# Performance work log

Measured on AMD Instinct MI355X. Metric: run time of the kernel, lower is better.

Reference implementation:

```python
import jax, jax.numpy as jnp
from jax import lax
import numpy as np

D_MODEL = 1024
BATCH = 4
SEQ = 4096
DEPTH = 2

GRID_W = 64
CTX_LEN = 256
HEAD_DIM = 64
ROPE_BASE = 10000.0
EPS = 1e-6
NEG = -1e30
A_Q_HEADS = D_MODEL // (2 * HEAD_DIM)
A_KV_HEADS = 2
WINDOW = 128
BLOCK = 128
B_DV = 128
B_DK = 64
B_HEADS = D_MODEL // (2 * B_DV)
GATE_RANK = 16
GATE_TAU = 16.0
GLA_CHUNK = 64
C_HEADS = D_MODEL // HEAD_DIM
NA_ROWS = 8
NA_COLS = 16
NA_QCOLS = 16
NA_KCOLS = 32
D_FF = -(-8 * D_MODEL // (3 * 256)) * 256

A_Q = A_Q_HEADS * HEAD_DIM
A_KV = A_KV_HEADS * HEAD_DIM
B_QK = B_HEADS * B_DK
B_V = B_HEADS * B_DV
AB_SIZES = (A_Q, A_KV, A_KV, B_QK, B_QK, B_V, B_V, GATE_RANK, GATE_RANK)
AB_SPLITS = [int(s) for s in np.cumsum(AB_SIZES)[:-1]]
AB_IN = int(sum(AB_SIZES))
AB_OUT = A_Q + B_V
N_EVEN = (DEPTH + 1) // 2
N_ODD = DEPTH // 2


def rms_norm(x, g):
    xf = x.astype(jnp.float32)
    y = xf * lax.rsqrt(jnp.mean(xf * xf, axis=-1, keepdims=True) + EPS)
    return (y * g.astype(jnp.float32)).astype(x.dtype)


def to_heads(t, n):
    b, s, _ = t.shape
    return t.reshape(b, s, n, -1).transpose(0, 2, 1, 3)


def from_heads(t):
    b, n, s, d = t.shape
    return t.transpose(0, 2, 1, 3).reshape(b, s, n * d)


def axial_angles(T):
    nf = HEAD_DIM // 4
    inv = ROPE_BASE ** (-jnp.arange(nf, dtype=jnp.float32) / nf)
    t = jnp.arange(T)
    row = (t // GRID_W).astype(jnp.float32)
    col = (t % GRID_W).astype(jnp.float32)
    return row[:, None] * inv[None, :], col[:, None] * inv[None, :]


def rope_2d(t, ang_r, ang_c):
    half = t.shape[-1] // 2
    def rot(u, ang):
        u1, u2 = jnp.split(u, 2, axis=-1)
        cos = jnp.cos(ang).astype(u.dtype)
        sin = jnp.sin(ang).astype(u.dtype)
        return jnp.concatenate([u1 * cos - u2 * sin, u2 * cos + u1 * sin], axis=-1)
    return jnp.concatenate([rot(t[..., :half], ang_r), rot(t[..., half:], ang_c)], axis=-1)


def window_attention(q, k, v, qc, kc, vc, sink, need_ctx):
    b, hq, T, dh = q.shape
    hkv = k.shape[1]
    g = hq // hkv
    nb = T // BLOCK
    scale = dh ** -0.5
    qb = q.reshape(b, hkv, g, nb, BLOCK, dh)

    def band(t):
        tp = jnp.pad(t, ((0, 0), (0, 0), (BLOCK, BLOCK), (0, 0))).reshape(b, hkv, nb + 2, BLOCK, dh)
        return jnp.concatenate([tp[:, :, :-2], tp[:, :, 1:-1], tp[:, :, 2:]], axis=3)

    kb, vb = band(k), band(v)
    s_loc = jnp.einsum('bhgnqd,bhnkd->bhgnqk', qb, kb).astype(jnp.float32) * scale
    qpos = jnp.arange(nb)[:, None] * BLOCK + jnp.arange(BLOCK)[None, :]
    kpos = (jnp.arange(nb)[:, None] - 1) * BLOCK + jnp.arange(3 * BLOCK)[None, :]
    valid = ((jnp.abs(qpos[:, :, None] - kpos[:, None, :]) <= WINDOW)
             & (kpos >= 0)[:, None, :] & (kpos < T)[:, None, :])
    s_loc = jnp.where(valid, s_loc, NEG)
    s_ctx = jnp.einsum('bhgnqd,bhld->bhgnql', qb, kc).astype(jnp.float32) * scale
    sink_f = sink.astype(jnp.float32).reshape(1, hkv, g, 1, 1, 1)
    sink_l = jnp.broadcast_to(sink_f, s_loc.shape[:-1] + (1,))
    p = jax.nn.softmax(jnp.concatenate([s_loc, s_ctx, sink_l], axis=-1), axis=-1)
    nk = 3 * BLOCK
    L = kc.shape[2]
    o = (jnp.einsum('bhgnqk,bhnkd->bhgnqd', p[..., :nk].astype(v.dtype), vb)
         + jnp.einsum('bhgnql,bhld->bhgnqd', p[..., nk:nk + L].astype(v.dtype), vc))
    o = o.reshape(b, hq, T, dh)
    oc = None
    if need_ctx:
        qcb = qc.reshape(b, hkv, g, L, dh)
        sc = jnp.einsum('bhgqd,bhkd->bhgqk', qcb, kc).astype(jnp.float32) * scale
        sink_c = jnp.broadcast_to(sink.astype(jnp.float32).reshape(1, hkv, g, 1, 1), sc.shape[:-1] + (1,))
        pc = jax.nn.softmax(jnp.concatenate([sc, sink_c], axis=-1), axis=-1)
        oc = jnp.einsum('bhgqk,bhkd->bhgqd', pc[..., :L].astype(vc.dtype), vc).reshape(b, hq, L, dh)
    return o, oc


def gla_chunked(q, k, v, log_a, s0):
    b, h, T, dk = q.shape
    dv = v.shape[-1]
    n = T // GLA_CHUNK
    r = lambda t: t.reshape(b, h, n, GLA_CHUNK, t.shape[-1])
    q, k, v, la = r(q), r(k), r(v), r(log_a)
    cum = jnp.cumsum(la, axis=3)
    cum_last = cum[:, :, :, -1:, :]
    qg = q * jnp.exp(cum)
    kg = k * jnp.exp(-cum)
    kd = k * jnp.exp(cum_last - cum)
    causal = jnp.tril(jnp.ones((GLA_CHUNK, GLA_CHUNK), dtype=bool))
    att = jnp.where(causal, jnp.einsum('bhncd,bhnsd->bhncs', qg, kg), 0.0)
    o = jnp.einsum('bhncs,bhnsv->bhncv', att, v)
    ds = jnp.einsum('bhncd,bhncv->bhndv', kd, v)
    decay = jnp.exp(cum_last[:, :, :, 0, :])

    def step(s, inp):
        dcy, d = inp
        return dcy[..., None] * s + d, s

    s_fin, s_in = lax.scan(step, s0, (jnp.moveaxis(decay, 2, 0), jnp.moveaxis(ds, 2, 0)))
    s_in = jnp.moveaxis(s_in, 0, 2)
    o = o + jnp.einsum('bhncd,bhndv->bhncv', qg, s_in)
    return o.reshape(b, h, T, dv), s_fin


def gla_final_state(k, v, log_a):
    cum = jnp.cumsum(log_a, axis=2)
    kd = k * jnp.exp(cum[:, :, -1:, :] - cum)
    return jnp.einsum('bhtd,bhtv->bhdv', kd, v)


def bidir_gla(q, k, v, lf, lb, qc, kc, vc, lfc, lbc, need_ctx):
    flip = lambda t: t[:, :, ::-1]
    b, h, _, dk = q.shape
    dv = v.shape[-1]
    oc = None
    if need_ctx:
        zero = jnp.zeros((b, h, dk, dv), jnp.float32)
        oc_f, sc_f = gla_chunked(qc, kc, vc, lfc, zero)
        oc_b, sc_b = gla_chunked(flip(qc), flip(kc), flip(vc), flip(lbc), zero)
        oc = oc_f + flip(oc_b)
    else:
        sc_f = gla_final_state(kc, vc, lfc)
        sc_b = gla_final_state(flip(kc), flip(vc), flip(lbc))
    o_f, _ = gla_chunked(q, k, v, lf, sc_f)
    o_b, _ = gla_chunked(flip(q), flip(k), flip(v), flip(lb), sc_b)
    return o_f + flip(o_b), oc


def parallel_window_gla(hl, hc, w_in, w_out, sink, gf_w, gf_b, gb_w, gb_b, norm_g, ang_r, ang_c, need_ctx):
    def project(h):
        aq, ak, av, bq, bk, bv, bo, rf, rb = jnp.split(h @ w_in, AB_SPLITS, axis=-1)
        log_f = jax.nn.log_sigmoid((rf @ gf_w + gf_b).astype(jnp.float32)) / GATE_TAU
        log_b = jax.nn.log_sigmoid((rb @ gb_w + gb_b).astype(jnp.float32)) / GATE_TAU
        a = (to_heads(aq, A_Q_HEADS), to_heads(ak, A_KV_HEADS), to_heads(av, A_KV_HEADS))
        g = (to_heads(bq, B_HEADS).astype(jnp.float32) * B_DK ** -0.5,
             to_heads(bk, B_HEADS).astype(jnp.float32),
             to_heads(bv, B_HEADS).astype(jnp.float32),
             to_heads(log_f, B_HEADS), to_heads(log_b, B_HEADS))
        return a, g, bo

    (aq, ak, av), (bq, bk, bv, lf, lb), bo = project(hl)
    (aqc, akc, avc), (bqc, bkc, bvc, lfc, lbc), boc = project(hc)
    aq = rope_2d(aq, ang_r, ang_c)
    ak = rope_2d(ak, ang_r, ang_c)
    oa, oac = window_attention(aq, ak, av, aqc, akc, avc, sink, need_ctx)
    ob, obc = bidir_gla(bq, bk, bv, lf, lb, bqc, bkc, bvc, lfc, lbc, need_ctx)

    def gla_out(o, og):
        o = o * lax.rsqrt(jnp.mean(o * o, axis=-1, keepdims=True) + EPS)
        o = o * norm_g.astype(jnp.float32).reshape(B_HEADS, 1, B_DV)
        return from_heads(o).astype(og.dtype) * jax.nn.silu(og)

    yl = jnp.concatenate([from_heads(oa), gla_out(ob, bo)], axis=-1) @ w_out
    yc = None
    if need_ctx:
        yc = jnp.concatenate([from_heads(oac), gla_out(obc, boc)], axis=-1) @ w_out
    return yl, yc


def neighbourhood_attention(q, k, v, kc, vc, rel_bias):
    b, h, T, dh = q.shape
    rows = T // GRID_W
    kh = min(NA_ROWS, rows)
    scale = dh ** -0.5
    n_seg = GRID_W // NA_QCOLS
    kg = k.reshape(b, h, rows, GRID_W, dh)
    vg = v.reshape(b, h, rows, GRID_W, dh)
    qcol = np.arange(GRID_W).reshape(n_seg, NA_QCOLS)
    cs = np.clip(qcol - NA_COLS // 2, 0, GRID_W - NA_COLS)
    seg_start = np.clip(np.arange(n_seg) * NA_QCOLS - NA_COLS // 2, 0, GRID_W - NA_KCOLS)
    keycol = seg_start[:, None] + np.arange(NA_KCOLS)[None, :]
    col_ok = (keycol[:, None, :] >= cs[:, :, None]) & (keycol[:, None, :] < cs[:, :, None] + NA_COLS)
    col_off = np.clip(keycol[:, None, :] - qcol[:, :, None] + NA_COLS - 1, 0, 2 * NA_COLS - 2)
    bias_cols = rel_bias.astype(jnp.float32)[:, :, col_off]
    col_ok = jnp.asarray(col_ok)[:, :, None, :]

    def row_block(args):
        r, q_row = args
        rs = jnp.clip(r - kh // 2, 0, rows - kh)
        k_seg = lax.dynamic_slice_in_dim(kg, rs, kh, axis=2)[:, :, :, keycol]
        v_seg = lax.dynamic_slice_in_dim(vg, rs, kh, axis=2)[:, :, :, keycol]
        q_seg = q_row.reshape(b, h, n_seg, NA_QCOLS, dh)
        s = jnp.einsum('bhjqd,bhrjkd->bhjqrk', q_seg, k_seg).astype(jnp.float32) * scale
        row_off = rs + jnp.arange(kh) - r + NA_ROWS - 1
        bias = bias_cols[:, row_off].transpose(0, 2, 3, 1, 4)
        s = jnp.where(col_ok, s + bias[None], NEG)
        s_loc = s.reshape(b, h, n_seg, NA_QCOLS, kh * NA_KCOLS)
        s_ctx = jnp.einsum('bhjqd,bhld->bhjql', q_seg, kc).astype(jnp.float32) * scale
        p = jax.nn.softmax(jnp.concatenate([s_loc, s_ctx], axis=-1), axis=-1)
        nloc = kh * NA_KCOLS
        p_loc = p[..., :nloc].reshape(b, h, n_seg, NA_QCOLS, kh, NA_KCOLS).astype(v.dtype)
        o = (jnp.einsum('bhjqrk,bhrjkd->bhjqd', p_loc, v_seg)
             + jnp.einsum('bhjql,bhld->bhjqd', p[..., nloc:].astype(vc.dtype), vc))
        return o.reshape(b, h, GRID_W, dh)

    q_rows = jnp.moveaxis(q.reshape(b, h, rows, GRID_W, dh), 2, 0)
    out = lax.map(row_block, (jnp.arange(rows), q_rows))
    return jnp.moveaxis(out, 0, 2).reshape(b, h, T, dh)


def neighbourhood_mixer(hl, hc, w_in, w_out, rel_bias, need_ctx):
    q, k, v = [to_heads(t, C_HEADS) for t in jnp.split(hl @ w_in, 3, axis=-1)]
    qc, kc, vc = [to_heads(t, C_HEADS) for t in jnp.split(hc @ w_in, 3, axis=-1)]
    yl = from_heads(neighbourhood_attention(q, k, v, kc, vc, rel_bias)) @ w_out
    yc = None
    if need_ctx:
        sc = jnp.einsum('bhqd,bhkd->bhqk', qc, kc).astype(jnp.float32) * HEAD_DIM ** -0.5
        pc = jax.nn.softmax(sc, axis=-1).astype(vc.dtype)
        yc = from_heads(jnp.einsum('bhqk,bhkd->bhqd', pc, vc)) @ w_out
    return yl, yc
# ... rest of the reference not shown
```

## Files before the change

kernel.hip:

```cpp
#include <hip/hip_runtime.h>
#include <hip/hip_cooperative_groups.h>
#include <cstdio>
#include <cstdint>
namespace cg = cooperative_groups;
namespace pg8 {
#define PG8_LAS __attribute__((address_space(3)))
typedef unsigned short bf16_t;
typedef short bf16x8 __attribute__((ext_vector_type(8)));
typedef float f32x4 __attribute__((ext_vector_type(4)));
typedef unsigned u32x4 __attribute__((ext_vector_type(4)));
constexpr int BM = 256, BK = 64, HALF = 128, HTB = HALF * BK * 2  , STAGE_BYTES = 8 * HTB, NXCD = 8, WGM = 8;

__host__ __device__ __forceinline__ int lds_byte(int r, int c) { const int st = (r >> 4) * 2 + (c >> 5), rr = r & 15, cc = c & 31, ob = rr * 64 + cc * 2; return st * 1024 + (ob ^ (((ob >> 9) & 1) << 5)); }
__host__ __device__ __forceinline__ void stage_rc(int b, int& R, int& C) { const int st = b / 1024, sb = b % 1024, swz = sb ^ (((sb >> 9) & 1) << 5); R = (st >> 1) * 16 + swz / 64; C = (st & 1) * 32 + (swz % 64) / 2; }
__host__ __device__ __forceinline__ int perm32(int rho) { const int n = rho >> 4, i = rho & 15; return 8 * (i >> 2) + 4 * n + (i & 3); }

struct Unit { int pm, pn; };
struct Gemm { const bf16_t* A; const bf16_t* Bt; int M, N, K, Kext; };

struct StaticOrder {
    int nM, nN, nwg, G, c;
    __host__ __device__ void init(int M, int N, int G_, int c_) { nM = M / BM; nN = N / BM; nwg = nM * nN; G = G_; c = c_; }
    __host__ __device__ bool next(int i, Unit& u) const {
        const long L = (long)i * G + c; if (L >= nwg) return false;
// ... 167 lines not shown
    nloc = mine > 0u ? mine : 1u; nx = cnt > 0u ? cnt : 1u;
}

__device__ __forceinline__ void xcd_barrier(const XcdBarrier& b) {
    asm volatile("s_waitcnt vmcnt(0)" ::: "memory");
    __syncthreads();
    if (threadIdx.x == 0) {
        unsigned* bar = b.bar;
        __builtin_amdgcn_s_waitcnt(0);
        unsigned nloc = b.st[0], nx = b.st[1];
        if (nloc == 0u) { xcd_barrier_complete(bar, b.x, nloc, nx); b.st[0] = nloc; b.st[1] = nx; }
        const unsigned old = xb_add(&bar[XB_XSUB(b.x)], 1u);
        const unsigned gen = old / nloc;
        if (old + 1u == (gen + 1u) * nloc) {
            __builtin_amdgcn_fence(__ATOMIC_RELEASE, "agent");
            asm volatile("s_waitcnt vmcnt(0)" ::: "memory");
            const unsigned og = xb_add(&bar[XB_TOP], 1u);
            const unsigned tg = og / nx;
            if (og + 1u == (tg + 1u) * nx) xb_add(&bar[XB_TOPGEN], 1u);
            else XB_SPIN(xb_ld(&bar[XB_TOPGEN]) == tg, bar);
            __builtin_amdgcn_fence(__ATOMIC_ACQUIRE, "agent");
            xb_add(&bar[XB_XGEN(b.x)], 1u);
            asm volatile("s_waitcnt vmcnt(0)" ::: "memory");
        } else {
            XB_SPIN(xb_ld(&bar[XB_XGEN(b.x)]) == gen, bar);
            __builtin_amdgcn_fence(__ATOMIC_ACQUIRE, "agent");
            asm volatile("s_waitcnt vmcnt(0)" ::: "memory");
        }
    }
    __syncthreads();
}

#define DI __device__ __forceinline__
#define LAS __attribute__((address_space(3)))
typedef unsigned short bf16;
typedef short bf16x8 __attribute__((ext_vector_type(8)));
typedef float f32x4 __attribute__((ext_vector_type(4)));
typedef unsigned u32x4 __attribute__((ext_vector_type(4)));
typedef unsigned u32x2 __attribute__((ext_vector_type(2)));

#ifndef COOP
#define COOP 1
#endif

constexpr int D = 1024, NBATCH = 4, SEQ = 4096, CTXL = 256, NLAT = NBATCH * SEQ, NCTX = NBATCH * CTXL, MT = NLAT + NCTX;
constexpr int FF = 2816, KEYS = SEQ + CTXL;
constexpr int LDP0 = 2560, LDP1 = 3072;
constexpr int C_AQ = 0, C_AK = 512, C_AV = 640, C_BQ = 768, C_BK = 1024, C_BV = 1280, C_BO = 1792, C_RF = 2304, C_RB = 2320;
constexpr float LOG2E = 1.4426950408889634f, EPS = 1e-6f;
constexpr int NCHUNK = 68;

constexpr size_t MiB = 1u << 20;
constexpr size_t WS_CTL = 0, WS_MOD = 1 * MiB, WS_XC = 2 * MiB, WS_WABI = 6 * MiB, WS_WABO = 11 * MiB, WS_WFI = 13 * MiB, WS_WFO = 35 * MiB, WS_WNI = 46 * MiB, WS_WNO = 52 * MiB;
constexpr size_t WS_HO = 54 * MiB, WS_YF = 88 * MiB, WS_P = 122 * MiB, WS_STC = 224 * MiB, WS_DEC = 228 * MiB, WS_END = 246 * MiB;
constexpr size_t WS_CUM0 = 207 * MiB, WS_CUM1 = 229 * MiB;
constexpr size_t WS_PART = 224 * MiB;
constexpr int LDS_BYTES = 147456;
constexpr int NWAVES = 8, NTHR = 512;

DI float bf2f(unsigned short h) { return __uint_as_float(((unsigned)h) << 16); }
DI unsigned pk2(float lo, float hi) { return pg8::cvt_pk_bf16(lo, hi); }
DI float wave_sum(float v) {
#pragma unroll
    for (int o = 1; o < 64; o <<= 1) v += __shfl_xor(v, o);
    return v;
}
DI float fast_exp2(float x) { return __builtin_amdgcn_exp2f(x); }
DI float silu_f(float g) { return g * __builtin_amdgcn_rcpf(1.0f + __expf(-g)); }
DI void unpack8(const bf16x8 v, float (&o)[8]) {
#pragma unroll
    for (int i = 0; i < 8; ++i) o[i] = bf2f((unsigned short)v[i]);
}
DI bf16x8 pack8(const float (&p)[8]) {
    u32x4 w; w.x = pk2(p[0], p[1]); w.y = pk2(p[2], p[3]); w.z = pk2(p[4], p[5]); w.w = pk2(p[6], p[7]);
    return __builtin_bit_cast(bf16x8, w);
}
#define MFMA16(a, b, c) __builtin_amdgcn_mfma_f32_16x16x32_bf16((a), (b), (c), 0, 0, 0)

struct EpiStore {
    static constexpr bool PERM = true, AFTER_DRAIN = false;
    bf16* O; int ldc;
    DI void operator()(const pg8::f32x4 (&acc)[2][2][4][2], const pg8::Unit& u, int wr, int wc, int fr, int fq) const {
        const int row0 = u.pm * 256 + wr * 64 + fr, col0 = u.pn * 256 + wc * 32 + 8 * fq;
#pragma unroll
        for (int ai = 0; ai < 2; ++ai)
#pragma unroll
            for (int m = 0; m < 4; ++m) { bf16* rowp = O + (size_t)(row0 + ai * 128 + m * 16) * ldc + col0;
#pragma unroll
                for (int bj = 0; bj < 2; ++bj) { const pg8::f32x4 v0 = acc[ai][bj][m][0], v1 = acc[ai][bj][m][1];
                    u32x4 w; w.x = pk2(v0[0], v0[1]); w.y = pk2(v0[2], v0[3]); w.z = pk2(v1[0], v1[1]); w.w = pk2(v1[2], v1[3]);
                    *(u32x4*)(rowp + bj * 128) = w; } }
    }
};
struct EpiSwiglu {
    static constexpr bool PERM = true, AFTER_DRAIN = false;
    bf16* O; int ldc;
    DI void operator()(const pg8::f32x4 (&acc)[2][2][4][2], const pg8::Unit& u, int wr, int wc, int fr, int fq) const {
        const int row0 = u.pm * 256 + wr * 64 + fr, col0 = u.pn * 128 + wc * 32 + 8 * fq;
#pragma unroll
        for (int ai = 0; ai < 2; ++ai)
#pragma unroll
            for (int m = 0; m < 4; ++m) { bf16* rowp = O + (size_t)(row0 + ai * 128 + m * 16) * ldc + col0;
                const pg8::f32x4 g0 = acc[ai][0][m][0], g1 = acc[ai][0][m][1], u0 = acc[ai][1][m][0], u1 = acc[ai][1][m][1];
                u32x4 w; w.x = pk2(silu_f(g0[0]) * u0[0], silu_f(g0[1]) * u0[1]); w.y = pk2(silu_f(g0[2]) * u0[2], silu_f(g0[3]) * u0[3]);
                w.z = pk2(silu_f(g1[0]) * u1[0], silu_f(g1[1]) * u1[1]); w.w = pk2(silu_f(g1[2]) * u1[2], silu_f(g1[3]) * u1[3]);
                *(u32x4*)rowp = w; }
    }
};

struct OneUnit {
    int pm, pn; bool has;
    DI bool next(int i, pg8::Unit& u) const { if (i != 0 || !has) return false; u.pm = pm; u.pn = pn; return true; }
    DI void a_ready(const pg8::Unit&) const {}
    DI void done(const pg8::Unit&) const {}
// ... 140 lines not shown
DI float xsum_quads(float x) {
    unsigned u = __float_as_uint(x);
    auto r = __builtin_amdgcn_permlane16_swap(u, u, false, false);
    u = __float_as_uint(__uint_as_float(r[0]) + __uint_as_float(r[1]));
    auto r2 = __builtin_amdgcn_permlane32_swap(u, u, false, false);
    return __uint_as_float(r2[0]) + __uint_as_float(r2[1]);
}
struct KVFrag { bf16x8 kf[2][2]; bf16x8 vf[4]; };
DI void kv_load(KVFrag& f, const bf16* kp, int kld, const bf16* vp, int vld, int fr, int fq) {
#pragma unroll
    for (int h = 0; h < 2; ++h)
#pragma unroll
        for (int ks = 0; ks < 2; ++ks) f.kf[h][ks] = *(const bf16x8*)(kp + (size_t)((fr >> 2) * 8 + h * 4 + (fr & 3)) * kld + ks * 32 + fq * 8);
#pragma unroll
    for (int nt = 0; nt < 4; ++nt) f.vf[nt] = *(const bf16x8*)(vp + (size_t)(nt * 16 + fr) * vld + fq * 8);
}
template <int MODE>
DI void attn_one(f32x4 (&o)[4], float& mrun, float& lrun, const bf16x8 (&qf)[2], const KVFrag& f, float sc2, int d0, unsigned okmask, const float (&bias)[8]) {
    f32x4 s0 = {0.f, 0.f, 0.f, 0.f}, s1 = {0.f, 0.f, 0.f, 0.f};
    s0 = MFMA16(f.kf[0][0], qf[0], s0); s0 = MFMA16(f.kf[0][1], qf[1], s0);
    s1 = MFMA16(f.kf[1][0], qf[0], s1); s1 = MFMA16(f.kf[1][1], qf[1], s1);
    float sv[8] = {s0[0], s0[1], s0[2], s0[3], s1[0], s1[1], s1[2], s1[3]};
    float mx = -1e30f;
#pragma unroll
    for (int i = 0; i < 8; ++i) {
        float t = sv[i] * sc2;
        if (MODE == 1) { const int dd = d0 - i; t = (dd >= -128 && dd <= 128) ? t : -1e30f; }
        if (MODE == 2) { t = ((okmask >> i) & 1u) ? t + bias[i] : -1e30f; }
        sv[i] = t; mx = fmaxf(mx, t);
    }
    mx = xmax_quads(mx);
    {
        const float mn = fmaxf(mrun, mx), alpha = fast_exp2(mrun - mn);
        lrun *= alpha; mrun = mn;
#pragma unroll
        for (int nt = 0; nt < 4; ++nt) o[nt] = o[nt] * alpha;
    }
    float p[8], ps = 0.f;
#pragma unroll
    for (int i = 0; i < 8; ++i) { p[i] = fast_exp2(sv[i] - mrun); ps += p[i]; }
    lrun += xsum_quads(ps);
    const bf16x8 pf = pack8(p);
#pragma unroll
    for (int nt = 0; nt < 4; ++nt) o[nt] = MFMA16(f.vf[nt], pf, o[nt]);
}
DI void attn_store1(const f32x4 (&o)[4], float lrun, bf16* op, int fq) {
    const float inv = 1.0f / lrun;
#pragma unroll
    for (int nt = 0; nt < 4; ++nt) { u32x2 w; w.x = pk2(o[nt][0] * inv, o[nt][1] * inv); w.y = pk2(o[nt][2] * inv, o[nt][3] * inv);
        *(u32x2*)(op + nt * 16 + fq * 4) = w; }
}

DI void window_attn_tile(const Args& a, int wt, int lane) {
    const bf16* P = (const bf16*)(a.ws + WS_P); const bf16* VtA = (const bf16*)(a.ws + WS_YF); bf16* O = (bf16*)(a.ws + WS_HO);
    const int fr = lane & 15, fq = lane >> 4;
    const bool isctx = wt >= 2048;
    int b, kvh, q0; size_t qrow;
    if (!isctx) { b = wt >> 9; kvh = (wt >> 8) & 1; q0 = (wt & 255) * 16; qrow = (size_t)b * SEQ + q0 + fr; }
    else { const int ct = wt - 2048; b = ct >> 5; kvh = (ct >> 4) & 1; q0 = (ct & 15) * 16; qrow = (size_t)NLAT + b * CTXL + q0 + fr; }
    bf16x8 qf[4][2]; f32x4 o[4][4]; float mrun[4], lrun[4];
#pragma unroll
    for (int g = 0; g < 4; ++g) {
#pragma unroll
        for (int ks = 0; ks < 2; ++ks) qf[g][ks] = *(const bf16x8*)(P + qrow * LDP0 + C_AQ + (kvh * 4 + g) * 64 + ks * 32 + fq * 8);
#pragma unroll
        for (int nt = 0; nt < 4; ++nt) o[g][nt] = (f32x4){0.f, 0.f, 0.f, 0.f};
        mrun[g] = a.in[I_SINK][kvh * 4 + g] * LOG2E; lrun[g] = 1.0f;
    }
    const float sc2 = 0.125f * LOG2E;
    const float nob[8] = {0.f, 0.f, 0.f, 0.f, 0.f, 0.f, 0.f, 0.f};
    const bf16* vbase = VtA + (size_t)((b * 2 + kvh) * 64) * KEYS;
    const bf16* kctx = P + (size_t)(NLAT + b * CTXL) * LDP0 + C_AK + kvh * 64;
    const bf16* kloc = P + (size_t)(b * SEQ) * LDP0 + C_AK + kvh * 64;
    const int tlo = (q0 - 128 > 0 ? q0 - 128 : 0) & ~31, thi = (q0 + 16 + 128 < SEQ) ? q0 + 16 + 128 : SEQ;
    const int ntile = isctx ? 8 : 8 + (thi - tlo + 31) / 32;
#define WIN_LOAD(F, t) do { const int t_ = (t); const int k0_ = t_ < 8 ? t_ * 32 : tlo + (t_ - 8) * 32; \
        kv_load(F, (t_ < 8 ? kctx : kloc) + (size_t)k0_ * LDP0, LDP0, vbase + (t_ < 8 ? SEQ : 0) + k0_, KEYS, fr, fq); } while (0)
#define WIN_PROC(F, t) do { const int t_ = (t); const int d0_ = t_ < 8 ? 0 : q0 + fr - (tlo + (t_ - 8) * 32) - fq * 8; \
        _Pragma("unroll") for (int g = 0; g < 4; ++g) attn_one<1>(o[g], mrun[g], lrun[g], qf[g], F, sc2, d0_, 0u, nob); } while (0)
    KVFrag A, B;
    WIN_LOAD(A, 0);
    for (int t = 0; t < ntile; t += 2) {
        WIN_LOAD(B, (t + 1 < ntile ? t + 1 : ntile - 1));
        WIN_PROC(A, t);
        WIN_LOAD(A, (t + 2 < ntile ? t + 2 : ntile - 1));
        if (t + 1 < ntile) WIN_PROC(B, t + 1);
    }
#undef WIN_LOAD
#undef WIN_PROC
#pragma unroll
    for (int g = 0; g < 4; ++g) attn_store1(o[g], lrun[g], O + qrow * D + (kvh * 4 + g) * 64, fq);
}

template <int NR>
DI void na_attn_group(const Args& a, int gid, int lane, LAS float* btab  ) {
    const bf16* P = (const bf16*)(a.ws + WS_P); const bf16* VtC = (const bf16*)(a.ws + WS_YF); bf16* O = (bf16*)(a.ws + WS_HO);
    const int fr = lane & 15, fq = lane >> 4;
    constexpr int NRG = 64 / NR; const int j = gid & 3, r0 = ((gid >> 2) % NRG) * NR, h = ((gid >> 2) / NRG) & 15, b = (gid >> 2) / (NRG * 16);
    { const float* relb = a.in[I_RELB] + h * 465;
      for (int i = lane; i < 465; i += 64) btab[i] = relb[i] * LOG2E;
      asm volatile("s_waitcnt vmcnt(0) lgkmcnt(0)" ::: "memory"); }
    bf16x8 qf[NR][2]; f32x4 o[NR][4]; float mrun[NR], lrun[NR];
#pragma unroll
    for (int qi = 0; qi < NR; ++qi) { const size_t qrow = (size_t)b * SEQ + (r0 + qi) * 64 + j * 16 + fr;
#pragma unroll
        for (int ks = 0; ks < 2; ++ks) qf[qi][ks] = *(const bf16x8*)(P + qrow * LDP1 + h * 64 + ks * 32 + fq * 8);
#pragma unroll
// ... 99 lines not shown
#pragma unroll
        for (int qi = 0; qi < 2; ++qi) attn_one<0>(o[qi], mrun[qi], lrun[qi], qf[qi], F, sc2, 0, 0u, nob); }
    int seg_start[2], cbase[2]; unsigned okmask[2];
#pragma unroll
    for (int qi = 0; qi < 2; ++qi) { const int j = jb + qi; seg_start[qi] = j == 0 ? 0 : (j == 1 ? 8 : (j == 2 ? 24 : 32));
        const int qcol = j * 16 + fr; const int cs = qcol - 8 < 0 ? 0 : (qcol - 8 > 48 ? 48 : qcol - 8);
        unsigned m = 0u;
#pragma unroll
        for (int i = 0; i < 8; ++i) { const int keycol = seg_start[qi] + fq * 8 + i; if (keycol >= cs && keycol < cs + 16) m |= 1u << i; }
        okmask[qi] = m; cbase[qi] = seg_start[qi] + fq * 8 - qcol + 15; }
    const int rsq = qr - 4 < 0 ? 0 : (qr - 4 > 56 ? 56 : qr - 4);
    for (int t = 0; t < nloc; ++t) {
        const int R = rsa + t, cur = t & 1;
        u32x4 kreg = {0u, 0u, 0u, 0u}, vreg = {0u, 0u, 0u, 0u};
        if (t + 1 < nloc) { kreg = *(const u32x4*)(kglob + (size_t)((R + 1) * 64 + srow) * LDP1 + sch); vreg = *(const u32x4*)(vglob + (size_t)((R + 1) * 64 + srow) * LDP1 + sch); }
        if (R >= rsq && R < rsq + 8) {
            const LAS float* rb = bt + (R - qr + 7) * 31;
#pragma unroll
            for (int qi = 0; qi < 2; ++qi) { KVFrag F; kv_load_lds(F, KR + cur * 4608 + seg_start[qi] * 72, VR + cur * 4608 + seg_start[qi] * 72, fr, fq);
                float bias[8];
#pragma unroll
                for (int e = 0; e < 8; ++e) { int co = cbase[qi] + e; co = co < 0 ? 0 : (co > 30 ? 30 : co); bias[e] = rb[co]; }
                attn_one<2>(o[qi], mrun[qi], lrun[qi], qf[qi], F, sc2, 0, okmask[qi], bias); }
        }
        if (t + 1 < nloc) { *(LAS u32x4*)(KR + (cur ^ 1) * 4608 + srow * 72 + sch) = kreg; *(LAS u32x4*)(VR + (cur ^ 1) * 4608 + srow * 72 + sch) = vreg; }
        __syncthreads();
    }
#pragma unroll
    for (int qi = 0; qi < 2; ++qi) attn_store1(o[qi], lrun[qi], O + ((size_t)b * SEQ + qr * 64 + (jb + qi) * 16 + fr) * D + h * 64, fq);
}

DI void vt_unit(const bf16* P, int ldp, int vcol, int nh, bf16* Vt, int unit, LAS unsigned char* scr, int lane) {
    const int kb = unit % 68, bh = unit / 68, h = bh % nh, b = bh / nh;
    const size_t row0 = kb < 64 ? (size_t)b * SEQ + kb * 64 : (size_t)NLAT + b * CTXL + (kb - 64) * 64;
    LAS unsigned short* t = (LAS unsigned short*)scr;
#pragma unroll
    for (int i = 0; i < 8; ++i) { const int key = (lane >> 3) + 8 * i, ch = lane & 7;
        const u32x4 v = *(const u32x4*)(P + (row0 + key) * ldp + vcol + h * 64 + ch * 8);
        *(LAS u32x4*)(t + key * 72 + ch * 8) = v; }
    asm volatile("s_waitcnt lgkmcnt(0)" ::: "memory");
    bf16* dst = Vt + (size_t)(bh * 64 + lane) * KEYS + kb * 64;
#pragma unroll
    for (int g8 = 0; g8 < 8; ++g8) { unsigned short e[8];
#pragma unroll
        for (int i = 0; i < 8; ++i) e[i] = t[(g8 * 8 + i) * 72 + lane];
        u32x4 w; w.x = e[0] | ((unsigned)e[1] << 16); w.y = e[2] | ((unsigned)e[3] << 16); w.z = e[4] | ((unsigned)e[5] << 16); w.w = e[6] | ((unsigned)e[7] << 16);
        *(u32x4*)(dst + g8 * 8) = w; }
    asm volatile("s_waitcnt lgkmcnt(0)" ::: "memory");
}

constexpr int L_GW = 0, L_CUM = 4608, L_A = 21248, L_B = 30464, L_ATT = 39680, L_VT = 48896, L_SSQ = 67328, L_TOT = 67840;
DI size_t chunk_row0(int b, int n) { return n < 64 ? (size_t)b * SEQ + n * 64 : (size_t)NLAT + b * CTXL + (n - 64) * 64; }
DI float* cum_ptr(const Args& a, int dir, int bh, int n) { return (float*)(a.ws + (dir ? WS_CUM1 : WS_CUM0)) + (size_t)(bh * NCHUNK + n) * 4096; }
DI float* st_ptr(const Args& a, int seq, int n) { return n < 64 ? a.out + (size_t)(seq * 64 + n) * 8192 : (float*)(a.ws + WS_STC) + (size_t)(seq * 4 + (n - 64)) * 8192; }

DI void gla_cum(const Args& a, LAS unsigned char* lds, const bf16* P, size_t row0, int h, int dir, int tid) {
    LAS float* rfl = (LAS float*)(lds + L_GW); LAS float* tot = (LAS float*)(lds + L_TOT); LAS float* cum = (LAS float*)(lds + L_CUM);
    const float* gw = a.in[dir ? I_GBW : I_GFW]; const float* gb = a.in[dir ? I_GBB : I_GFB];
    const int lane = tid & 63, w = tid >> 6;
    { const int c = tid >> 3, r2 = (tid & 7) * 2; const unsigned v = *(const unsigned*)(P + (row0 + c) * LDP0 + (dir ? C_RB : C_RF) + r2);
      rfl[c * 16 + r2] = __uint_as_float(v << 16); rfl[c * 16 + r2 + 1] = __uint_as_float(v & 0xffff0000u); }
    float gwr[16];
#pragma unroll
    for (int r = 0; r < 16; ++r) gwr[r] = gw[r * 256 + h * 64 + lane];
    const float gbv = gb[h * 64 + lane];
    __syncthreads();
    float la[8];
#pragma unroll
    for (int i = 0; i < 8; ++i) { const int c = w * 8 + i; float x = gbv;
#pragma unroll
        for (int r = 0; r < 16; ++r) x += rfl[c * 16 + r] * gwr[r];
        la[i] = (fminf(x, 0.f) - __logf(1.0f + __expf(-fabsf(x)))) * (1.0f / 16.0f); }
    if (dir == 0) {
#pragma unroll
        for (int i = 1; i < 8; ++i) la[i] += la[i - 1];
        tot[w * 64 + lane] = la[7];
    } else {
#pragma unroll
        for (int i = 6; i >= 0; --i) la[i] += la[i + 1];
        tot[w * 64 + lane] = la[0];
    }
    __syncthreads();
    float off = 0.f;
#pragma unroll
    for (int w2 = 0; w2 < 8; ++w2) { const float t = tot[w2 * 64 + lane]; off += ((dir == 0) ? (w2 < w) : (w2 > w)) ? t : 0.f; }
#pragma unroll
    for (int i = 0; i < 8; ++i) cum[(w * 8 + i) * 65 + lane] = la[i] + off;
    __syncthreads();
}
DI void gla_load_vt(LAS unsigned char* lds, const bf16* P, size_t row0, int h, int tid) {
    LAS unsigned short* vT = (LAS unsigned short*)(lds + L_VT);
    const int c = tid >> 3, dg = tid & 7;
    const bf16* vp = P + (row0 + c) * LDP0 + C_BV + h * 128 + dg * 16;
    const bf16x8 v0 = *(const bf16x8*)vp, v1 = *(const bf16x8*)(vp + 8);
#pragma unroll
    for (int e = 0; e < 8; ++e) { vT[(dg * 16 + e) * 72 + c] = (unsigned short)v0[e]; vT[(dg * 16 + 8 + e) * 72 + c] = (unsigned short)v1[e]; }
}
DI void gla_g1_unit(const Args& a, LAS unsigned char* lds, int unit, int tid, int lane, int wave) {
    const bf16* P = (const bf16*)(a.ws + WS_P);
    const int n = unit % NCHUNK, seq = unit / NCHUNK, dir = seq & 1, h = (seq >> 1) & 3, b = seq >> 3;
    const size_t row0 = chunk_row0(b, n);
    const bf16x8 kraw = *(const bf16x8*)(P + (row0 + (tid >> 3)) * LDP0 + C_BK + h * 64 + (tid & 7) * 8);
    gla_load_vt(lds, P, row0, h, tid);
    gla_cum(a, lds, P, row0, h, dir, tid);
    LAS float* cum = (LAS float*)(lds + L_CUM); LAS unsigned short* kdT = (LAS unsigned short*)(lds + L_A); LAS unsigned short* vT = (LAS unsigned short*)(lds + L_VT);
    const int cend = dir ? 0 : 63;
    { const int c = tid >> 3, dg = tid & 7; float kk[8]; unpack8(kraw, kk);
#pragma unroll
      for (int dd = 0; dd < 8; ++dd) { const int d = dg * 8 + dd; const float v = kk[dd] * __expf(cum[cend * 65 + d] - cum[c * 65 + d]); kdT[d * 72 + c] = (unsigned short)(pk2(v, 0.f) & 0xffffu); } }
    { const int c = tid >> 3, dg = tid & 7; float* cp = cum_ptr(a, dir, seq >> 1, n) + c * 64 + dg * 8;
      *(f32x4*)cp = (f32x4){cum[c * 65 + dg * 8], cum[c * 65 + dg * 8 + 1], cum[c * 65 + dg * 8 + 2], cum[c * 65 + dg * 8 + 3]};
      *(f32x4*)(cp + 4) = (f32x4){cum[c * 65 + dg * 8 + 4], cum[c * 65 + dg * 8 + 5], cum[c * 65 + dg * 8 + 6], cum[c * 65 + dg * 8 + 7]}; }
    if (tid < 64) ((float*)(a.ws + WS_DEC))[(size_t)(seq * NCHUNK + n) * 64 + tid] = __expf(cum[cend * 65 + tid]);
    __syncthreads();
    const int fr = lane & 15, fq = lane >> 4;
    bf16x8 av[2];
#pragma unroll
    for (int ks = 0; ks < 2; ++ks) av[ks] = *(const LAS bf16x8*)(vT + (wave * 16 + fr) * 72 + ks * 32 + fq * 8);
    float* st = st_ptr(a, seq, n);
#pragma unroll
    for (int nt = 0; nt < 4; ++nt) { f32x4 acc = {0.f, 0.f, 0.f, 0.f};
#pragma unroll
        for (int ks = 0; ks < 2; ++ks) { const bf16x8 bk = *(const LAS bf16x8*)(kdT + (nt * 16 + fr) * 72 + ks * 32 + fq * 8); acc = MFMA16(av[ks], bk, acc); }
#pragma unroll
        for (int r = 0; r < 4; ++r) st[(wave * 16 + fq * 4 + r) * 64 + nt * 16 + fr] = acc[r]; }
    __syncthreads();
}
DI void gla_scan(const Args& a, int tid) {
    const float* DEC = (const float*)(a.ws + WS_DEC);
    for (int e = blockIdx.x * NTHR + tid; e < 32 * 8192; e += gridDim.x * NTHR) {
        const int seq = e >> 13, el = e & 8191, dk = el & 63, dir = seq & 1;
        float S = 0.f;
        for (int s4 = 0; s4 < NCHUNK; s4 += 4) {
            float* p[4]; float t[4], dc[4];
#pragma unroll
            for (int i = 0; i < 4; ++i) { const int step = s4 + i; const int n = dir == 0 ? (step < 4 ? 64 + step : step - 4) : (step < 4 ? 67 - step : 67 - step);
                p[i] = st_ptr(a, seq, n) + el; t[i] = *p[i]; dc[i] = DEC[(size_t)(seq * NCHUNK + n) * 64 + dk]; }
#pragma unroll
            for (int i = 0; i < 4; ++i) { *p[i] = S; S = dc[i] * S + t[i]; }
        }
    }
}
DI void gla_g3_unit(const Args& a, LAS unsigned char* lds, int unit, int tid, int lane, int wave) {
    const bf16* P = (const bf16*)(a.ws + WS_P); bf16* O = (bf16*)(a.ws + WS_HO);
    const int n = unit % NCHUNK, bh = unit / NCHUNK, h = bh & 3, b = bh >> 2;
    const size_t row0 = chunk_row0(b, n);
    LAS float* cum = (LAS float*)(lds + L_CUM); LAS unsigned short* qg = (LAS unsigned short*)(lds + L_A); LAS unsigned short* kg = (LAS unsigned short*)(lds + L_B);
    LAS unsigned short* att = (LAS unsigned short*)(lds + L_ATT); LAS unsigned short* vT = (LAS unsigned short*)(lds + L_VT); LAS float* ssq = (LAS float*)(lds + L_SSQ);
    const int fr = lane & 15, fq = lane >> 4, ct = wave & 3, dvh = wave >> 2;
    gla_load_vt(lds, P, row0, h, tid);
    f32x4 acc[4];
#pragma unroll
    for (int nt = 0; nt < 4; ++nt) acc[nt] = (f32x4){0.f, 0.f, 0.f, 0.f};
    const bf16x8 qraw = *(const bf16x8*)(P + (row0 + (tid >> 3)) * LDP0 + C_BQ + h * 64 + (tid & 7) * 8), kraw = *(const bf16x8*)(P + (row0 + (tid >> 3)) * LDP0 + C_BK + h * 64 + (tid & 7) * 8);
    for (int dir = 0; dir < 2; ++dir) {
        const float* cp = cum_ptr(a, dir, bh, n) + (tid >> 3) * 64 + (tid & 7) * 8;
        const f32x4 c0 = *(const f32x4*)cp, c1 = *(const f32x4*)(cp + 4);
        const float* st = st_ptr(a, (bh * 2 + dir), n);
        f32x4 sraw[4][2][2];
#pragma unroll
        for (int nt = 0; nt < 4; ++nt)
#pragma unroll
            for (int ks = 0; ks < 2; ++ks) { const float* sp = st + ((dvh * 4 + nt) * 16 + fr) * 64 + ks * 32 + fq * 8; sraw[nt][ks][0] = *(const f32x4*)sp; sraw[nt][ks][1] = *(const f32x4*)(sp + 4); }
        { const int c = tid >> 3, dg = tid & 7; float qq[8], kk[8], oq[8], ok[8];
          const float cu8[8] = {c0[0], c0[1], c0[2], c0[3], c1[0], c1[1], c1[2], c1[3]};
          unpack8(qraw, qq); unpack8(kraw, kk);
#pragma unroll
          for (int dd = 0; dd < 8; ++dd) { const float cu = cu8[dd]; oq[dd] = qq[dd] * 0.125f * __expf(cu); ok[dd] = kk[dd] * __expf(-cu); }
          *(LAS bf16x8*)(qg + c * 72 + dg * 8) = pack8(oq); *(LAS bf16x8*)(kg + c * 72 + dg * 8) = pack8(ok); }
        __syncthreads();
        bf16x8 bq[2];
#pragma unroll
        for (int ks = 0; ks < 2; ++ks) bq[ks] = *(const LAS bf16x8*)(qg + (ct * 16 + fr) * 72 + ks * 32 + fq * 8);
#pragma unroll
        for (int si = 0; si < 2; ++si) { const int st = dvh * 2 + si; f32x4 s = {0.f, 0.f, 0.f, 0.f};
#pragma unroll
            for (int ks = 0; ks < 2; ++ks) { const bf16x8 ak = *(const LAS bf16x8*)(kg + (st * 16 + fr) * 72 + ks * 32 + fq * 8); s = MFMA16(ak, bq[ks], s); }
            const int cpos = ct * 16 + fr; float pv[4];
#pragma unroll
            for (int r = 0; r < 4; ++r) { const int spos = st * 16 + fq * 4 + r; const bool keep = dir == 0 ? (spos <= cpos) : (spos >= cpos); pv[r] = keep ? s[r] : 0.f; }
            u32x2 w; w.x = pk2(pv[0], pv[1]); w.y = pk2(pv[2], pv[3]);
            *(LAS u32x2*)(att + cpos * 72 + st * 16 + fq * 4) = w; }
        __syncthreads();
        bf16x8 ba[2];
#pragma unroll
        for (int ks = 0; ks < 2; ++ks) ba[ks] = *(const LAS bf16x8*)(att + (ct * 16 + fr) * 72 + ks * 32 + fq * 8);
#pragma unroll
        for (int nt = 0; nt < 4; ++nt) { const int dvt = dvh * 4 + nt;
#pragma unroll
            for (int ks = 0; ks < 2; ++ks) {
                const bf16x8 av = *(const LAS bf16x8*)(vT + (dvt * 16 + fr) * 72 + ks * 32 + fq * 8);
                acc[nt] = MFMA16(av, ba[ks], acc[nt]);
                const f32x4 s0 = sraw[nt][ks][0], s1 = sraw[nt][ks][1];
                const float sf[8] = {s0[0], s0[1], s0[2], s0[3], s1[0], s1[1], s1[2], s1[3]};
                acc[nt] = MFMA16(pack8(sf), bq[ks], acc[nt]); } }
        __syncthreads();
    }
    float sq = 0.f;
#pragma unroll
    for (int nt = 0; nt < 4; ++nt) sq += (acc[nt][0] * acc[nt][0] + acc[nt][1] * acc[nt][1]) + (acc[nt][2] * acc[nt][2] + acc[nt][3] * acc[nt][3]);
    sq += __shfl_xor(sq, 16); sq += __shfl_xor(sq, 32);
    if (fq == 0) ssq[wave * 16 + fr] = sq;
    __syncthreads();
    const float tot = ssq[wave * 16 + fr] + ssq[(wave ^ 4) * 16 + fr];
    const float rstd = __builtin_amdgcn_rsqf(tot * (1.0f / 128.0f) + EPS);
    const size_t row = row0 + ct * 16 + fr;
#pragma unroll
    for (int nt = 0; nt < 4; ++nt) { const int dv0 = (dvh * 4 + nt) * 16 + fq * 4;
        const f32x4 g4 = *(const f32x4*)(a.in[I_GNORM] + h * 128 + dv0);
        const u32x2 bw = *(const u32x2*)(P + row * LDP0 + C_BO + h * 128 + dv0);
        const float g0 = __uint_as_float(bw.x << 16), g1 = __uint_as_float(bw.x & 0xffff0000u), g2 = __uint_as_float(bw.y << 16), g3 = __uint_as_float(bw.y & 0xffff0000u);
        u32x2 w; w.x = pk2(acc[nt][0] * rstd * g4[0] * silu_f(g0), acc[nt][1] * rstd * g4[1] * silu_f(g1));
        w.y = pk2(acc[nt][2] * rstd * g4[2] * silu_f(g2), acc[nt][3] * rstd * g4[3] * silu_f(g3));
        *(u32x2*)(O + row * D + 512 + h * 128 + dv0) = w; }
    __syncthreads();
}

DI void rope_row(bf16* prow, int t, int lane) {
    const int prow_pos = t >> 6, pcol_pos = t & 63;
#pragma unroll
    for (int i = 0; i < 5; ++i) { const int pi = lane + 64 * i, head = pi >> 5, rem = pi & 31, half = rem >> 4, j = rem & 15;
        const int c1 = head * 64 + half * 32 + j, pos = half ? pcol_pos : prow_pos;
        const float cs = ROPE_COS[pos * 16 + j], sn = ROPE_SIN[pos * 16 + j];
        const float u1 = bf2f(prow[c1]), u2 = bf2f(prow[c1 + 16]);
        prow[c1] = (unsigned short)(pk2(u1 * cs - u2 * sn, 0.f) & 0xffffu); prow[c1 + 16] = (unsigned short)(pk2(u2 * cs + u1 * sn, 0.f) & 0xffffu); }
}

constexpr int NPHASE = 19;
#ifndef NA_NR
#define NA_NR 2
#endif
#ifndef PROBE_MASK
#define PROBE_MASK 0u
#endif
#define REPS(k) (((PROBE_MASK >> (k)) & 1u) ? 2 : 1)
__global__ void __launch_bounds__(NTHR, 2) fwd_kernel(Args a) {
    extern __shared__ __attribute__((aligned(16))) unsigned char lds_raw[];
    LAS unsigned char* lds = (LAS unsigned char*)lds_raw;
    const int tid = threadIdx.x, lane = tid & 63, wave = __builtin_amdgcn_readfirstlane(tid >> 6);
    const int G = gridDim.x, gw = blockIdx.x * NWAVES + wave, NGW = G * NWAVES;
    unsigned char* ws = a.ws;
    const int lo = a.ph_lo, hi = a.ph_hi;
#define IN(k) (lo <= (k) && (k) < hi)
#ifndef PROBE_SYNC
#define PROBE_SYNC 1
#endif
    volatile LAS unsigned* MISC = (volatile LAS unsigned*)(lds + 131072 + 320);
    if (tid < 32) MISC[tid] = 0u;
    __syncthreads();
    unsigned* barw = (unsigned*)(ws + WS_CTL);
    XcdBarrier xbar; xbar.bar = barw; xbar.x = 0; xbar.st = MISC + 8;
    if (hi - lo > 1) {
        if (blockIdx.x == 0) { for (int i = tid; i < XCD_BAR_WORDS; i += NTHR) barw[i] = 0u; }
        cg::this_grid().sync();
        xbar = xcd_barrier_post(barw, MISC + 8);
    }
#define SEAM(k) do { if (IN(k) && IN((k) + 1)) { for (int sr_ = 0; sr_ < PROBE_SYNC; ++sr_) xcd_barrier(xbar); } } while (0)
    bf16* H = (bf16*)(ws + WS_HO); bf16* YF = (bf16*)(ws + WS_YF); bf16* P = (bf16*)(ws + WS_P);

    if (IN(0)) { for (int rep = 0; rep < REPS(0); ++rep) { phase_prologue(a, lds, tid, lane, wave); __syncthreads(); } } SEAM(0);
    if (IN(1)) { for (int rep = 0; rep < REPS(1); ++rep) phase_rows(a, 0, 0, lane, wave); } SEAM(1);
    if (IN(2)) { pg8::Gemm g{H, (const bf16*)(ws + WS_WABI), MT, LDP0, D, D}; pg8::StaticOrder S; S.init(MT, LDP0, G, (int)blockIdx.x);
        EpiStore E{P, LDP0}; pg8::gemm_phase<EpiStore, pg8::StaticOrder, true, true>(lds, g, S, E); if (REPS(2) > 1) { pg8::gemm_phase<EpiStore, pg8::StaticOrder, true, true>(lds, g, S, E); } } SEAM(2);
    if (IN(3)) {
        for (int rep = 0; rep < REPS(3); ++rep) for (int u = blockIdx.x; u < 32 * NCHUNK; u += G) gla_g1_unit(a, lds, u, tid, lane, wave);
        __syncthreads();
        for (int m = gw; m < NLAT; m += NGW) rope_row(P + (size_t)m * LDP0, m & 4095, lane);
        for (int u = gw; u < NBATCH * 2 * 68; u += NGW) vt_unit(P, LDP0, C_AV, 2, YF, u, lds + wave * 16384, lane);
    } SEAM(3);
    if (IN(4)) {
        for (int rep = 0; rep < REPS(4); ++rep) for (int wt = gw; wt < 2176; wt += NGW) window_attn_tile(a, wt, lane);
        gla_scan(a, tid);
    } SEAM(4);
    if (IN(5)) { for (int rep = 0; rep < REPS(5); ++rep) for (int u = blockIdx.x; u < 16 * NCHUNK; u += G) gla_g3_unit(a, lds, u, tid, lane, wave); } SEAM(5);
    if (IN(6)) { pg8::Gemm g{H, (const bf16*)(ws + WS_WABO), NLAT, D, D, D}; pg8::StaticOrder S; S.init(NLAT, D, G, (int)blockIdx.x);
        EpiStore E{YF, D}; pg8::gemm_phase<EpiStore, pg8::StaticOrder, true, true>(lds, g, S, E); if (REPS(6) > 1) { pg8::gemm_phase<EpiStore, pg8::StaticOrder, true, true>(lds, g, S, E); }
        { const int bx = (int)blockIdx.x, kc = bx >> 4, uu = bx & 15; OneUnit S1{uu >> 2, uu & 3, bx < 64};
          pg8::Gemm g1{H + (size_t)NLAT * D + kc * 256, (const bf16*)(ws + WS_WABO) + kc * 256, NCTX, D, D, 256};
          EpiStore E1{(bf16*)(ws + WS_PART) + (size_t)kc * NCTX * D, D}; pg8::gemm_phase<EpiStore, OneUnit, true, true>(lds, g1, S1, E1); } } SEAM(6);
    if (IN(7)) { for (int rep = 0; rep < REPS(7); ++rep) phase_rows(a, 1, 0, lane, wave); } SEAM(7);
    if (IN(8)) { pg8::Gemm g{H, (const bf16*)(ws + WS_WFI), MT, 2 * FF, D, D}; pg8::StaticOrder S; S.init(MT, 2 * FF, G, (int)blockIdx.x);
        EpiSwiglu E{P, FF}; pg8::gemm_phase<EpiSwiglu, pg8::StaticOrder, true, true>(lds, g, S, E); if (REPS(8) > 1) { pg8::gemm_phase<EpiSwiglu, pg8::StaticOrder, true, true>(lds, g, S, E); } } SEAM(8);
    if (IN(9)) { pg8::Gemm g{P, (const bf16*)(ws + WS_WFO), NLAT, D, FF, FF}; pg8::StaticOrder S; S.init(NLAT, D, G, (int)blockIdx.x);
        EpiStore E{YF, D}; pg8::gemm_phase<EpiStore, pg8::StaticOrder, true, true>(lds, g, S, E); if (REPS(9) > 1) { pg8::gemm_phase<EpiStore, pg8::StaticOrder, true, true>(lds, g, S, E); }
        { const int bx = (int)blockIdx.x, kc = bx >> 4, uu = bx & 15; OneUnit S1{uu >> 2, uu & 3, bx < 176};
          pg8::Gemm g1{P + (size_t)NLAT * FF + kc * 256, (const bf16*)(ws + WS_WFO) + kc * 256, NCTX, D, FF, 256};
          EpiStore E1{(bf16*)(ws + WS_PART) + (size_t)kc * NCTX * D, D}; pg8::gemm_phase<EpiStore, OneUnit, true, true>(lds, g1, S1, E1); } } SEAM(9);
    if (IN(10)) { phase_rows(a, 2, 0, lane, wave); } SEAM(10);
    if (IN(11)) { pg8::Gemm g{H, (const bf16*)(ws + WS_WNI), MT, LDP1, D, D}; pg8::StaticOrder S; S.init(MT, LDP1, G, (int)blockIdx.x);
        EpiStore E{P, LDP1}; pg8::gemm_phase<EpiStore, pg8::StaticOrder, true, true>(lds, g, S, E); if (REPS(11) > 1) { pg8::gemm_phase<EpiStore, pg8::StaticOrder, true, true>(lds, g, S, E); } } SEAM(11);
    if (IN(13)) { for (int rep = 0; rep < REPS(13); ++rep) for (int u = blockIdx.x; u < 1024; u += G) na_attn_unit(a, lds, u, tid, lane, wave); } SEAM(13);
    if (IN(14)) { pg8::Gemm g{H, (const bf16*)(ws + WS_WNO), NLAT, D, D, D}; pg8::StaticOrder S; S.init(NLAT, D, G, (int)blockIdx.x);
        EpiStore E{YF, D}; pg8::gemm_phase<EpiStore, pg8::StaticOrder, true, true>(lds, g, S, E); if (REPS(14) > 1) { pg8::gemm_phase<EpiStore, pg8::StaticOrder, true, true>(lds, g, S, E); } } SEAM(14);
    if (IN(15)) { phase_rows(a, 1, 1, lane, wave); } SEAM(15);
    if (IN(16)) { pg8::Gemm g{H, (const bf16*)(ws + WS_WFI) + (size_t)5632 * 1024, NLAT, 2 * FF, D, D}; pg8::StaticOrder S; S.init(NLAT, 2 * FF, G, (int)blockIdx.x);
        EpiSwiglu E{P, FF}; pg8::gemm_phase<EpiSwiglu, pg8::StaticOrder, true, true>(lds, g, S, E); if (REPS(16) > 1) { pg8::gemm_phase<EpiSwiglu, pg8::StaticOrder, true, true>(lds, g, S, E); } } SEAM(16);
    if (IN(17)) { pg8::Gemm g{P, (const bf16*)(ws + WS_WFO) + (size_t)1024 * FF, NLAT, D, FF, FF}; pg8::StaticOrder S; S.init(NLAT, D, G, (int)blockIdx.x);
        EpiStore E{YF, D}; pg8::gemm_phase<EpiStore, pg8::StaticOrder, true, true>(lds, g, S, E); if (REPS(17) > 1) { pg8::gemm_phase<EpiStore, pg8::StaticOrder, true, true>(lds, g, S, E); } } SEAM(17);
    if (IN(18)) { phase_rows(a, 2, 1, lane, wave); }
#undef IN
#undef SEAM
}

extern "C" void kernel_launch(void* const* d_in, const int* in_sizes, int n_in, void* d_out, int out_size, void* d_ws, size_t ws_size, hipStream_t stream) {
    static int grid = 0;
    if (grid == 0) {
        if (n_in != 23 || out_size != NLAT * D || ws_size < WS_END) { fprintf(stderr, "kernel_launch: unexpected problem shape (n_in %d, out %d, ws %zu)\n", n_in, out_size, ws_size); grid = -1; return; }
        int dev = 0, cus = 0, per_cu = 0;
        (void)hipGetDevice(&dev); (void)hipDeviceGetAttribute(&cus, hipDeviceAttributeMultiprocessorCount, dev);
        if (hipFuncSetAttribute((const void*)fwd_kernel, hipFuncAttributeMaxDynamicSharedMemorySize, LDS_BYTES) != hipSuccess) { fprintf(stderr, "kernel_launch: hipFuncSetAttribute failed\n"); grid = -1; return; }
        (void)hipOccupancyMaxActiveBlocksPerMultiprocessor(&per_cu, (const void*)fwd_kernel, NTHR, LDS_BYTES);
        if (per_cu < 1) per_cu = 1;
        (void)hipGetLastError();
        grid = cus * per_cu;
    }
    if (grid < 0) return;
    Args a{};
    for (int i = 0; i < 23; ++i) a.in[i] = (const float*)d_in[i];
    a.out = (float*)d_out; a.ws = (unsigned char*)d_ws;
#if COOP
    a.ph_lo = 0; a.ph_hi = NPHASE;
// ... 8 lines not shown
```

Baseline: 1.360 ms.

## Store GLA chunk states in bf16 and move transposed V to its own buffer

After: 1.336 ms. About the same (-1.8%).

```diff
diff --git a/kernel.hip b/kernel.hip
--- a/kernel.hip
+++ b/kernel.hip
@@ -243,14 +243,17 @@
 
 constexpr size_t MiB = 1u << 20;
 constexpr size_t WS_CTL = 0, WS_MOD = 1 * MiB, WS_XC = 2 * MiB, WS_WABI = 6 * MiB, WS_WABO = 11 * MiB, WS_WFI = 13 * MiB, WS_WFO = 35 * MiB, WS_WNI = 46 * MiB, WS_WNO = 52 * MiB;
-constexpr size_t WS_HO = 54 * MiB, WS_YF = 88 * MiB, WS_P = 122 * MiB, WS_STC = 224 * MiB, WS_DEC = 228 * MiB, WS_END = 246 * MiB;
+constexpr size_t WS_HO = 54 * MiB, WS_YF = 88 * MiB, WS_P = 122 * MiB, WS_STC = 224 * MiB, WS_DEC = 228 * MiB, WS_END = 251 * MiB;
 constexpr size_t WS_CUM0 = 207 * MiB, WS_CUM1 = 229 * MiB;
+constexpr size_t WS_VTA = 246 * MiB;
 constexpr size_t WS_PART = 224 * MiB;
 constexpr int LDS_BYTES = 147456;
 constexpr int NWAVES = 8, NTHR = 512;
 
 DI float bf2f(unsigned short h) { return __uint_as_float(((unsigned)h) << 16); }
-DI unsigned pk2(float lo, float hi) { return pg8::cvt_pk_bf16(lo, hi); }
+typedef float f32x2_t __attribute__((ext_vector_type(2)));
+typedef __bf16 bf16x2_t __attribute__((ext_vector_type(2)));
+DI unsigned pk2(float lo, float hi) { const f32x2_t v = {lo, hi}; const bf16x2_t b = __builtin_convertvector(v, bf16x2_t); return __builtin_bit_cast(unsigned, b); }
 DI float wave_sum(float v) {
 #pragma unroll
     for (int o = 1; o < 64; o <<= 1) v += __shfl_xor(v, o);
@@ -497,7 +500,7 @@
 }
 
 DI void window_attn_tile(const Args& a, int wt, int lane) {
-    const bf16* P = (const bf16*)(a.ws + WS_P); const bf16* VtA = (const bf16*)(a.ws + WS_YF); bf16* O = (bf16*)(a.ws + WS_HO);
+    const bf16* P = (const bf16*)(a.ws + WS_P); const bf16* VtA = (const bf16*)(a.ws + WS_VTA); bf16* O = (bf16*)(a.ws + WS_HO);
     const int fr = lane & 15, fq = lane >> 4;
     const bool isctx = wt >= 2048;
     int b, kvh, q0; size_t qrow;
@@ -703,7 +706,7 @@
 constexpr int L_GW = 0, L_CUM = 4608, L_A = 21248, L_B = 30464, L_ATT = 39680, L_VT = 48896, L_SSQ = 67328, L_TOT = 67840;
 DI size_t chunk_row0(int b, int n) { return n < 64 ? (size_t)b * SEQ + n * 64 : (size_t)NLAT + b * CTXL + (n - 64) * 64; }
 DI float* cum_ptr(const Args& a, int dir, int bh, int n) { return (float*)(a.ws + (dir ? WS_CUM1 : WS_CUM0)) + (size_t)(bh * NCHUNK + n) * 4096; }
-DI float* st_ptr(const Args& a, int seq, int n) { return n < 64 ? a.out + (size_t)(seq * 64 + n) * 8192 : (float*)(a.ws + WS_STC) + (size_t)(seq * 4 + (n - 64)) * 8192; }
+DI bf16* st_ptr(const Args& a, int seq, int n) { return n < 64 ? (bf16*)(a.ws + WS_YF) + (size_t)(seq * 64 + n) * 8192 : (bf16*)(a.ws + WS_STC) + (size_t)(seq * 4 + (n - 64)) * 8192; }
 
 DI void gla_cum(const Args& a, LAS unsigned char* lds, const bf16* P, size_t row0, int h, int dir, int tid) {
     LAS float* rfl = (LAS float*)(lds + L_GW); LAS float* tot = (LAS float*)(lds + L_TOT); LAS float* cum = (LAS float*)(lds + L_CUM);
@@ -768,27 +771,28 @@
     bf16x8 av[2];
 #pragma unroll
     for (int ks = 0; ks < 2; ++ks) av[ks] = *(const LAS bf16x8*)(vT + (wave * 16 + fr) * 72 + ks * 32 + fq * 8);
-    float* st = st_ptr(a, seq, n);
+    bf16* st = st_ptr(a, seq, n);
 #pragma unroll
     for (int nt = 0; nt < 4; ++nt) { f32x4 acc = {0.f, 0.f, 0.f, 0.f};
 #pragma unroll
-        for (int ks = 0; ks < 2; ++ks) { const bf16x8 bk = *(const LAS bf16x8*)(kdT + (nt * 16 + fr) * 72 + ks * 32 + fq * 8); acc = MFMA16(av[ks], bk, acc); }
-#pragma unroll
-        for (int r = 0; r < 4; ++r) st[(wave * 16 + fq * 4 + r) * 64 + nt * 16 + fr] = acc[r]; }
+        for (int ks = 0; ks < 2; ++ks) { const bf16x8 bk = *(const LAS bf16x8*)(kdT + (nt * 16 + fr) * 72 + ks * 32 + fq * 8); acc = MFMA16(bk, av[ks], acc); }
+        u32x2 w; w.x = pk2(acc[0], acc[1]); w.y = pk2(acc[2], acc[3]);
+        *(u32x2*)(st + (wave * 16 + fr) * 64 + nt * 16 + fq * 4) = w; }
     __syncthreads();
 }
 DI void gla_scan(const Args& a, int tid) {
     const float* DEC = (const float*)(a.ws + WS_DEC);
-    for (int e = blockIdx.x * NTHR + tid; e < 32 * 8192; e += gridDim.x * NTHR) {
-        const int seq = e >> 13, el = e & 8191, dk = el & 63, dir = seq & 1;
-        float S = 0.f;
+    for (int e2 = blockIdx.x * NTHR + tid; e2 < 32 * 4096; e2 += gridDim.x * NTHR) {
+        const int seq = e2 >> 12, el = (e2 & 4095) * 2, dk = el & 63, dir = seq & 1;
+        float S0 = 0.f, S1 = 0.f;
         for (int s4 = 0; s4 < NCHUNK; s4 += 4) {
-            float* p[4]; float t[4], dc[4];
-#pragma unroll
-            for (int i = 0; i < 4; ++i) { const int step = s4 + i; const int n = dir == 0 ? (step < 4 ? 64 + step : step - 4) : (step < 4 ? 67 - step : 67 - step);
-                p[i] = st_ptr(a, seq, n) + el; t[i] = *p[i]; dc[i] = DEC[(size_t)(seq * NCHUNK + n) * 64 + dk]; }
-#pragma unroll
-            for (int i = 0; i < 4; ++i) { *p[i] = S; S = dc[i] * S + t[i]; }
+            unsigned* p[4]; unsigned t[4]; float d0[4], d1[4];
+#pragma unroll
+            for (int i = 0; i < 4; ++i) { const int step = s4 + i; const int n = dir == 0 ? (step < 4 ? 64 + step : step - 4) : 67 - step;
+                p[i] = (unsigned*)(st_ptr(a, seq, n) + el); t[i] = *p[i];
+                const float* dp = DEC + (size_t)(seq * NCHUNK + n) * 64 + dk; d0[i] = dp[0]; d1[i] = dp[1]; }
+#pragma unroll
+            for (int i = 0; i < 4; ++i) { *p[i] = pk2(S0, S1); S0 = d0[i] * S0 + __uint_as_float(t[i] << 16); S1 = d1[i] * S1 + __uint_as_float(t[i] & 0xffff0000u); }
         }
     }
 }
@@ -807,12 +811,12 @@
     for (int dir = 0; dir < 2; ++dir) {
         const float* cp = cum_ptr(a, dir, bh, n) + (tid >> 3) * 64 + (tid & 7) * 8;
         const f32x4 c0 = *(const f32x4*)cp, c1 = *(const f32x4*)(cp + 4);
-        const float* st = st_ptr(a, (bh * 2 + dir), n);
-        f32x4 sraw[4][2][2];
+        const bf16* st = st_ptr(a, (bh * 2 + dir), n);
+        bf16x8 sraw[4][2];
 #pragma unroll
         for (int nt = 0; nt < 4; ++nt)
 #pragma unroll
-            for (int ks = 0; ks < 2; ++ks) { const float* sp = st + ((dvh * 4 + nt) * 16 + fr) * 64 + ks * 32 + fq * 8; sraw[nt][ks][0] = *(const f32x4*)sp; sraw[nt][ks][1] = *(const f32x4*)(sp + 4); }
+            for (int ks = 0; ks < 2; ++ks) sraw[nt][ks] = *(const bf16x8*)(st + ((dvh * 4 + nt) * 16 + fr) * 64 + ks * 32 + fq * 8);
         { const int c = tid >> 3, dg = tid & 7; float qq[8], kk[8], oq[8], ok[8];
           const float cu8[8] = {c0[0], c0[1], c0[2], c0[3], c1[0], c1[1], c1[2], c1[3]};
           unpack8(qraw, qq); unpack8(kraw, kk);
@@ -842,9 +846,7 @@
             for (int ks = 0; ks < 2; ++ks) {
                 const bf16x8 av = *(const LAS bf16x8*)(vT + (dvt * 16 + fr) * 72 + ks * 32 + fq * 8);
                 acc[nt] = MFMA16(av, ba[ks], acc[nt]);
-                const f32x4 s0 = sraw[nt][ks][0], s1 = sraw[nt][ks][1];
-                const float sf[8] = {s0[0], s0[1], s0[2], s0[3], s1[0], s1[1], s1[2], s1[3]};
-                acc[nt] = MFMA16(pack8(sf), bq[ks], acc[nt]); } }
+                acc[nt] = MFMA16(sraw[nt][ks], bq[ks], acc[nt]); } }
         __syncthreads();
     }
     float sq = 0.f;
@@ -917,7 +919,7 @@
         for (int rep = 0; rep < REPS(3); ++rep) for (int u = blockIdx.x; u < 32 * NCHUNK; u += G) gla_g1_unit(a, lds, u, tid, lane, wave);
         __syncthreads();
         for (int m = gw; m < NLAT; m += NGW) rope_row(P + (size_t)m * LDP0, m & 4095, lane);
-        for (int u = gw; u < NBATCH * 2 * 68; u += NGW) vt_unit(P, LDP0, C_AV, 2, YF, u, lds + wave * 16384, lane);
+        for (int u = gw; u < NBATCH * 2 * 68; u += NGW) vt_unit(P, LDP0, C_AV, 2, (bf16*)(ws + WS_VTA), u, lds + wave * 16384, lane);
     } SEAM(3);
     if (IN(4)) {
         for (int rep = 0; rep < REPS(4); ++rep) for (int wt = gw; wt < 2176; wt += NGW) window_attn_tile(a, wt, lane);
```
